# Performance work log

Hardware: AMD Instinct MI355X
Metric: run time of the kernel (lower is better)

The kernel has to match this reference:

```python
"""Hybrid bidirectional encoder trunk: 4 interleaved layers (HGRN2 -> 2-D neighbourhood attention -> MLA -> HGRN2).

Each layer: x += 0.5*SwiGLU(RMSNorm(x)); x += Mixer_(i mod 3)(RMSNorm(x)); x += 0.5*SwiGLU(RMSNorm(x)).
Input x: (BATCH, SEQ, D_MODEL) float32. Output: (BATCH, SEQ, D_MODEL).
"""
import jax, jax.numpy as jnp
from jax import lax
import numpy as np

D_MODEL = 1024
BATCH = 8
SEQ = 4096
DEPTH = 4

N_MIXERS = 3
GRID_W = 64
D_FF = 2816
NORM_EPS = 1e-6
HG_HEADS = 8
HG_DK = D_MODEL // HG_HEADS
HG_DV = D_MODEL // HG_HEADS
HG_CHUNK = 16
NA_HEADS = 16
NA_HEAD_DIM = D_MODEL // NA_HEADS
NA_WIN_R = 8
NA_WIN_C = 16
MLA_HEADS = 16
MLA_Q_LORA = 768
MLA_KV_LORA = 256
MLA_NOPE = 64
MLA_ROPE = 32
MLA_V = 64
ROPE_THETA = 10000.0
Q_BLOCK = 128
N_A = (DEPTH + 2) // 3
N_B = (DEPTH + 1) // 3
N_C = DEPTH // 3
NEG_INF = -1e30


def _rms_norm(x, g):
    xf = x.astype(jnp.float32)
    y = xf * lax.rsqrt(jnp.mean(xf * xf, axis=-1, keepdims=True) + NORM_EPS)
    return (y * g.astype(jnp.float32)).astype(x.dtype)


def _swiglu(x, w_gu, w_down):
    g, u = jnp.split(x @ w_gu, 2, axis=-1)
    return (jax.nn.silu(g) * u) @ w_down


def _rope(x, pos):
    half = x.shape[-1] // 2
    inv_freq = ROPE_THETA ** (-jnp.arange(half, dtype=jnp.float32) / half)
    ang = pos.astype(jnp.float32)[:, None] * inv_freq[None, :]
    cos = jnp.cos(ang)[:, None, :]
    sin = jnp.sin(ang)[:, None, :]
    xf = x.astype(jnp.float32)
    x1, x2 = xf[..., :half], xf[..., half:]
    return jnp.concatenate([x1 * cos - x2 * sin, x2 * cos + x1 * sin], axis=-1).astype(x.dtype)


def _gla_chunk_scan(q, k, v, logf):
    H, T, dk = q.shape
    dv = v.shape[-1]
    n = T // HG_CHUNK
    q = q.reshape(H, n, HG_CHUNK, dk)
    k = k.reshape(H, n, HG_CHUNK, dk)
    v = v.reshape(H, n, HG_CHUNK, dv)
    b = jnp.cumsum(logf.reshape(H, n, HG_CHUNK, dk), axis=2)
    tri = np.tril(np.ones((HG_CHUNK, HG_CHUNK), dtype=bool))[:, :, None]
    diff = b[:, :, :, None, :] - b[:, :, None, :, :]
    decay = jnp.where(tri, jnp.exp(jnp.where(tri, diff, 0.0)), 0.0)
    attn = jnp.einsum('hntd,hntsd,hnsd->hnts', q, decay, k)
    o_intra = jnp.einsum('hnts,hnsv->hntv', attn, v)
    b_last = b[:, :, -1, :]
    q_inter = q * jnp.exp(b)
    k_inter = k * jnp.exp(b_last[:, :, None, :] - b)
    chunk_kv = jnp.einsum('hncd,hncv->hndv', k_inter, v)

    def step(state, inp):
        q_c, dl, kv_c = inp
        o_c = jnp.einsum('hcd,hdv->hcv', q_c, state)
        state = jnp.exp(dl)[..., None] * state + kv_c
        return state, o_c

    s0 = jnp.zeros((H, dk, dv), q.dtype)
    _, o_inter = lax.scan(step, s0, (q_inter.transpose(1, 0, 2, 3), b_last.transpose(1, 0, 2), chunk_kv.transpose(1, 0, 2, 3)))
    o = o_intra + o_inter.transpose(1, 0, 2, 3)
    return o.reshape(H, T, dv)


def _hgrn2_mixer(h, w_in, g_norm, w_out, lb):
    B, T, _ = h.shape
    q, zf, zb, i, g = jnp.split(h @ w_in, 5, axis=-1)

    def to_heads(t, d):
        return t.reshape(B, T, HG_HEADS, d).transpose(0, 2, 1, 3).astype(jnp.float32)

    lbh = lb.astype(jnp.float32).reshape(HG_HEADS, 1, HG_DK)
    log_lb = jnp.log(lbh)
    log_1m_lb = jnp.log1p(-lbh)

    def forget(z):
        logf = jnp.logaddexp(log_lb, log_1m_lb + jax.nn.log_sigmoid(to_heads(z, HG_DK)))
        return 1.0 - jnp.exp(logf), logf

    k_f, logf_f = forget(zf)
    k_b, logf_b = forget(zb)
    qh = to_heads(q, HG_DK) * (HG_DK ** -0.5)
    vh = to_heads(i, HG_DV)

    def per_seq(a):
        q_s, kf_s, lf_s, kb_s, lbw_s, v_s = a
        fwd = _gla_chunk_scan(q_s, kf_s, v_s, lf_s)
        bwd = _gla_chunk_scan(q_s[:, ::-1], kb_s[:, ::-1], v_s[:, ::-1], lbw_s[:, ::-1])[:, ::-1]
        return fwd + bwd

    o = lax.map(per_seq, (qh, k_f, logf_f, k_b, logf_b, vh))
    o = o.transpose(0, 2, 1, 3)
    gh = g.reshape(B, T, HG_HEADS, HG_DV).astype(jnp.float32)
    o = _rms_norm(o, g_norm) * jax.nn.silu(gh)
    return o.reshape(B, T, D_MODEL).astype(h.dtype) @ w_out


def _na_mixer(h, w_in, q_norm, k_norm, rpb, w_out):
    B, T, _ = h.shape
    rows = T // GRID_W
    win_r = min(NA_WIN_R, rows)
    q, k, v = jnp.split(h @ w_in, 3, axis=-1)
    shp = (B, rows, GRID_W, NA_HEADS, NA_HEAD_DIM)
    q = _rms_norm(q.reshape(shp), q_norm)
    k = _rms_norm(k.reshape(shp), k_norm)
    v = v.reshape(shp)
    cols = np.arange(GRID_W)
    col_start = np.clip(cols - NA_WIN_C // 2, 0, GRID_W - NA_WIN_C)
    col_mask = (cols[None, :] >= col_start[:, None]) & (cols[None, :] < col_start[:, None] + NA_WIN_C)
    col_off = np.clip(cols[None, :] - cols[:, None] + NA_WIN_C - 1, 0, 2 * NA_WIN_C - 2)
    rpb_cols = rpb.astype(jnp.float32)[:, :, col_off]
    scale = NA_HEAD_DIM ** -0.5

    def attend_row(r):
        r0 = jnp.clip(r - win_r // 2, 0, rows - win_r)
        q_r = lax.dynamic_index_in_dim(q, r, axis=1, keepdims=False)
        k_blk = lax.dynamic_slice_in_dim(k, r0, win_r, axis=1)
        v_blk = lax.dynamic_slice_in_dim(v, r0, win_r, axis=1)
        s = jnp.einsum('bqhd,brkhd->bhqrk', q_r, k_blk).astype(jnp.float32) * scale
        row_off = r0 + jnp.arange(win_r) - r + NA_WIN_R - 1
        bias = jnp.take(rpb_cols, row_off, axis=1).transpose(0, 2, 1, 3)
        s = jnp.where(col_mask[:, None, :], s + bias, NEG_INF)
        p = jax.nn.softmax(s.reshape(B, NA_HEADS, GRID_W, win_r * GRID_W), axis=-1)
        p = p.reshape(B, NA_HEADS, GRID_W, win_r, GRID_W).astype(v.dtype)
        return jnp.einsum('bhqrk,brkhd->bqhd', p, v_blk)

    o = lax.map(attend_row, jnp.arange(rows))
    o = o.transpose(1, 0, 2, 3, 4).reshape(B, T, D_MODEL)
    return o @ w_out


def _dense_attention_blocks(q, k, v):
    B, T, H, dqk = q.shape
    n_blk = T // Q_BLOCK
    scale = dqk ** -0.5
    q_blocks = q.reshape(B, n_blk, Q_BLOCK, H, dqk).transpose(1, 0, 2, 3, 4)

    def attend(q_b):
        s = jnp.einsum('bqhd,bkhd->bhqk', q_b, k).astype(jnp.float32) * scale
        p = jax.nn.softmax(s, axis=-1).astype(v.dtype)
        return jnp.einsum('bhqk,bkhd->bqhd', p, v)

    o = lax.map(attend, q_blocks)
    return o.transpose(1, 0, 2, 3, 4).reshape(B, T, H * v.shape[-1])


def _mla_mixer(h, w_in, q_a_norm, w_uq, kv_a_norm, w_ukv, q_norm, k_norm, w_out):
    B, T, _ = h.shape
    c = h @ w_in
    c_q = c[..., :MLA_Q_LORA]
    c_kv = c[..., MLA_Q_LORA:MLA_Q_LORA + MLA_KV_LORA]
    k_rope = c[..., MLA_Q_LORA + MLA_KV_LORA:]
    q = (_rms_norm(c_q, q_a_norm) @ w_uq).reshape(B, T, MLA_HEADS, MLA_NOPE + MLA_ROPE)
    kv = (_rms_norm(c_kv, kv_a_norm) @ w_ukv).reshape(B, T, MLA_HEADS, MLA_NOPE + MLA_V)
    k_rope = jnp.broadcast_to(k_rope[:, :, None, :], (B, T, MLA_HEADS, MLA_ROPE))
    k = jnp.concatenate([kv[..., :MLA_NOPE], k_rope], axis=-1)
    v = kv[..., MLA_NOPE:]
    q = _rms_norm(q, q_norm)
    k = _rms_norm(k, k_norm)
    pos = jnp.arange(T)
    q = jnp.concatenate([q[..., :MLA_NOPE], _rope(q[..., MLA_NOPE:], pos)], axis=-1)
    k = jnp.concatenate([k[..., :MLA_NOPE], _rope(k[..., MLA_NOPE:], pos)], axis=-1)
    return _dense_attention_blocks(q, k, v) @ w_out


def setup_inputs(seed: int = 0) -> dict:
    key = jax.random.key(seed)
    ks = iter(jax.random.split(key, 32))

    def nrm(shape, scale):
        return jax.random.normal(next(ks), shape, jnp.float32) * scale

    def gain(shape):
        return 1.0 + nrm(shape, 0.02)

    D = D_MODEL
    qk_dim = MLA_NOPE + MLA_ROPE
    return {
        'x': nrm((BATCH, SEQ, D), 1.0),
        'ffn1_norm': gain((DEPTH, D)),
        'ffn1_w_gu': nrm((DEPTH, D, 2 * D_FF), D ** -0.5),
        'ffn1_w_down': nrm((DEPTH, D_FF, D), D_FF ** -0.5),
        'mix_norm': gain((DEPTH, D)),
        'ffn2_norm': gain((DEPTH, D)),
        'ffn2_w_gu': nrm((DEPTH, D, 2 * D_FF), D ** -0.5),
        'ffn2_w_down': nrm((DEPTH, D_FF, D), D_FF ** -0.5),
        'hg_lb_logits': nrm((DEPTH, HG_HEADS * HG_DK), 0.5),
        'hg_w_in': nrm((N_A, D, 5 * D), D ** -0.5),
        'hg_g_norm': gain((N_A, HG_DV)),
        'hg_w_out': nrm((N_A, D, D), D ** -0.5),
        'na_w_in': nrm((N_B, D, 3 * D), D ** -0.5),
        'na_q_norm': gain((N_B, NA_HEAD_DIM)),
        'na_k_norm': gain((N_B, NA_HEAD_DIM)),
        'na_rpb': nrm((N_B, NA_HEADS, 2 * NA_WIN_R - 1, 2 * NA_WIN_C - 1), 0.2),
        'na_w_out': nrm((N_B, D, D), D ** -0.5),
        'mla_w_in': nrm((N_C, D, MLA_Q_LORA + MLA_KV_LORA + MLA_ROPE), D ** -0.5),
        'mla_q_a_norm': gain((N_C, MLA_Q_LORA)),
        'mla_w_uq': nrm((N_C, MLA_Q_LORA, MLA_HEADS * qk_dim), MLA_Q_LORA ** -0.5),
        'mla_kv_a_norm': gain((N_C, MLA_KV_LORA)),
        'mla_w_ukv': nrm((N_C, MLA_KV_LORA, MLA_HEADS * (MLA_NOPE + MLA_V)), MLA_KV_LORA ** -0.5),
        'mla_q_norm': gain((N_C, qk_dim)),
        'mla_k_norm': gain((N_C, qk_dim)),
        'mla_w_out': nrm((N_C, MLA_HEADS * MLA_V, D), (MLA_HEADS * MLA_V) ** -0.5),
    }


def reference(x, ffn1_norm, ffn1_w_gu, ffn1_w_down, mix_norm, ffn2_norm, ffn2_w_gu, ffn2_w_down,
              hg_lb_logits, hg_w_in, hg_g_norm, hg_w_out,
              na_w_in, na_q_norm, na_k_norm, na_rpb, na_w_out,
              mla_w_in, mla_q_a_norm, mla_w_uq, mla_kv_a_norm, mla_w_ukv, mla_q_norm, mla_k_norm, mla_w_out):
    gam = jnp.cumsum(jax.nn.softmax(hg_lb_logits.astype(jnp.float32), axis=0), axis=0)
    lb_all = gam - gam[0:1]
    ia = ib = ic = 0
    for layer in range(DEPTH):
        x = x + 0.5 * _swiglu(_rms_norm(x, ffn1_norm[layer]), ffn1_w_gu[layer], ffn1_w_down[layer])
        h = _rms_norm(x, mix_norm[layer])
        kind = layer % N_MIXERS
        if kind == 0:
            y = _hgrn2_mixer(h, hg_w_in[ia], hg_g_norm[ia], hg_w_out[ia], lb_all[layer])
            ia += 1
        elif kind == 1:
            y = _na_mixer(h, na_w_in[ib], na_q_norm[ib], na_k_norm[ib], na_rpb[ib], na_w_out[ib])
            ib += 1
        else:
            y = _mla_mixer(h, mla_w_in[ic], mla_q_a_norm[ic], mla_w_uq[ic], mla_kv_a_norm[ic], mla_w_ukv[ic],
                           mla_q_norm[ic], mla_k_norm[ic], mla_w_out[ic])
            ic += 1
        x = x + y
        x = x + 0.5 * _swiglu(_rms_norm(x, ffn2_norm[layer]), ffn2_w_gu[layer], ffn2_w_down[layer])
    return x
```

## Files before the change

### kernel.hip

```cpp
#include <hip/hip_runtime.h>
#include <hip/hip_cooperative_groups.h>
#include <cstdio>
#include <cstdint>
namespace cg = cooperative_groups;

#ifndef MULTI_LAUNCH
#define MULTI_LAUNCH 0
#endif

typedef unsigned short u16;
typedef unsigned int u32;
using bf16x8 = __attribute__((ext_vector_type(8))) short;
using bf16x4 = __attribute__((ext_vector_type(4))) short;
using f32x4 = __attribute__((ext_vector_type(4))) float;
using u32x2 = __attribute__((ext_vector_type(2))) unsigned int;
using u32x4 = __attribute__((ext_vector_type(4))) unsigned int;

#define DI __device__ __forceinline__
#define MFMA32(a, b, c) __builtin_amdgcn_mfma_f32_16x16x32_bf16((a), (b), (c), 0, 0, 0)

constexpr int MTOK = 32768;
constexpr float EPS = 1e-6f;
constexpr float LOG2E = 1.4426950408889634f;

// ... 20 lines not shown
};

DI u32 f2bf(float x) { u32 u = __float_as_uint(x); u += 0x7fffu + ((u >> 16) & 1u); return u >> 16; }
typedef __bf16 bf16v2 __attribute__((ext_vector_type(2)));
typedef float f32v2 __attribute__((ext_vector_type(2)));
DI u32 pack2(float a, float b) { f32v2 v = {a, b}; bf16v2 r = __builtin_convertvector(v, bf16v2); return __builtin_bit_cast(u32, r); }
DI float bflo(u32 w) { return __uint_as_float(w << 16); }
DI float bfhi(u32 w) { return __uint_as_float(w & 0xffff0000u); }
DI float bfget(const u32x4& v, int e) { u32 w = v[e >> 1]; return (e & 1) ? bfhi(w) : bflo(w); }
DI u32x2 pack4(const f32x4& v) { u32x2 r; r[0] = pack2(v[0], v[1]); r[1] = pack2(v[2], v[3]); return r; }
DI bf16x8 pack8(const f32x4& a, const f32x4& b) {
  u32x4 r; r[0] = pack2(a[0], a[1]); r[1] = pack2(a[2], a[3]); r[2] = pack2(b[0], b[1]); r[3] = pack2(b[2], b[3]);
  return __builtin_bit_cast(bf16x8, r);
}
DI bf16x8 cat4(const bf16x4& lo, const bf16x4& hi) { return __builtin_shufflevector(lo, hi, 0, 1, 2, 3, 4, 5, 6, 7); }
DI float wave_sum(float v) {
#pragma unroll
  for (int o = 32; o > 0; o >>= 1) v += __shfl_xor(v, o);
  return v;
}
DI float sigmoidf_(float z) { return __builtin_amdgcn_rcpf(1.f + __expf(-z)); }
DI float siluf_(float z) { return z * __builtin_amdgcn_rcpf(1.f + __expf(-z)); }
DI int otid() { int t = threadIdx.x; asm volatile("" : "+v"(t)); return t; }
DI int vtid() { return otid() & 255; }
DI int vbid() { return blockIdx.x * 2 + (otid() >> 8); }
DI int vgrid() { return gridDim.x * 2; }
DI f32x4 zero4() { f32x4 z = {0.f, 0.f, 0.f, 0.f}; return z; }

DI void init_tables(const Params& p) {
  float* LB = (float*)(p.ws + OFF_TAB); float* RC = LB + 4096; float* RS = RC + 65536;
  const int gt = vbid() * 256 + vtid(), gs = vgrid() * 256;
  for (int c = gt; c < 1024; c += gs) {
    float l0 = p.hg_lb_logits[c], l1 = p.hg_lb_logits[1024 + c], l2 = p.hg_lb_logits[2048 + c], l3 = p.hg_lb_logits[3072 + c];
    float mx = fmaxf(fmaxf(l0, l1), fmaxf(l2, l3));
    float e0 = expf(l0 - mx), e1 = expf(l1 - mx), e2 = expf(l2 - mx), e3 = expf(l3 - mx);
    float inv = 1.f / (e0 + e1 + e2 + e3);
    LB[c] = 0.f; LB[1024 + c] = e1 * inv; LB[2048 + c] = (e1 + e2) * inv; LB[3072 + c] = (e1 + e2 + e3) * inv;
  }
// ... 89 lines not shown
        ss = wave_sum(ss);
        const float rstd = rsqrtf(ss * (1.f / 1024.f) + EPS);
#pragma unroll
        for (int i = 0; i < 4; ++i) {
          f32x4 y = v[j][i] * rstd * g[i];
          *(u32x2*)(dst + (size_t)rj * 1024 + i * 256 + lane * 4) = pack4(y);
          if (copy_dst) *(f32x4*)(copy_dst + (size_t)rj * 1024 + i * 256 + lane * 4) = v[j][i];
        }
      }
    }
  }
}

#define GLDS16(gp, lp) __builtin_amdgcn_global_load_lds((const unsigned*)(gp), (unsigned*)(lp), 16, 0, 0)

constexpr int G_STAGE = 32768, G_WOFF = 16384, G_NS = 4, G_MT = 8;

template <class Epi>
DI void gemm_phase(const u16* __restrict__ A, int lda, const u16* __restrict__ W, int K, int Mrows, int Ncols, const Epi& epi, char* smem) {
  const int mtn = Mrows >> 8, ntn = Ncols >> 8;
  const int ntiles = mtn * ntn, nk = K >> 5;
  constexpr int GM = 16;
  const int bid = blockIdx.x, gsz = gridDim.x;
  const int my_tiles = bid < ntiles ? (ntiles - bid + gsz - 1) / gsz : 0;
  const int total = my_tiles * nk;
  if (total > 0) {
    const int tid = otid(), lane = tid & 63, wid = tid >> 6;
    const int wm = wid >> 2, wn = wid & 3, fr = lane & 15, fq = lane >> 4;
    f32x4 acc[4][G_MT];
#pragma unroll
    for (int i = 0; i < 4; ++i)
#pragma unroll
      for (int j = 0; j < G_MT; ++j) acc[i][j] = zero4();
    const int lrow = tid >> 2, lc = (tid & 3) ^ ((tid >> 4) & 3);
    char* sdst = smem + tid * 16;
    const int ro = (fq ^ (fr >> 2)) * 16;
    const char* sa_rd = smem + (wm * 128 + fr) * 64 + ro;
    const char* sw_rd = smem + G_WOFF + (wn * 64 + fr) * 64 + ro;
    int ij = 0, ik = 0;
    const u16 *ga, *gw;
    {
      const int tile = bid, group = tile / (GM * ntn), rem = tile % (GM * ntn);
      const int mt = group * GM + (rem % GM), nt = rem / GM;
      ga = A + ((size_t)mt * 256 + lrow) * lda + lc * 8; gw = W + ((size_t)nt * 256 + lrow) * K + lc * 8;
    }
    __builtin_amdgcn_s_barrier();
    asm volatile("" ::: "memory");
#define G_ADV() do { if (++ik == nk) { ik = 0; ++ij; if (ij < my_tiles) { \
        const int tile = bid + ij * gsz, group = tile / (GM * ntn), rem = tile % (GM * ntn); \
        const int mt = group * GM + (rem % GM), nt = rem / GM; \
        ga = A + ((size_t)mt * 256 + lrow) * lda + lc * 8; gw = W + ((size_t)nt * 256 + lrow) * K + lc * 8; } } } while (0)
#define G_ISSUE(SLOT) do { \
      const int k0_ = ik << 5; char* sd_ = sdst + (SLOT) * G_STAGE; \
      GLDS16(ga + k0_, sd_); GLDS16(ga + (size_t)128 * lda + k0_, sd_ + 8192); \
      GLDS16(gw + k0_, sd_ + G_WOFF); GLDS16(gw + (size_t)128 * K + k0_, sd_ + G_WOFF + 8192); \
      G_ADV(); } while (0)
    G_ISSUE(0);
    if (total > 1) G_ISSUE(1);
    if (total > 2) G_ISSUE(2);
    int slot = 0, ck = 0, cj = 0;
    for (int step = 0; step < total; ++step) {
      const int remn = total - 1 - step;
      if (remn >= 2) asm volatile("s_waitcnt vmcnt(8)" ::: "memory");
      else if (remn == 1) asm volatile("s_waitcnt vmcnt(4)" ::: "memory");
      else asm volatile("s_waitcnt vmcnt(0)" ::: "memory");
      __builtin_amdgcn_s_barrier();
      asm volatile("" ::: "memory");
      const bool doiss = step + 3 < total;
      int isl = slot + 3; if (isl >= G_NS) isl -= G_NS;
      char* sd2 = sdst + isl * G_STAGE;
      const int k02 = ik << 5;
      const int cur = slot * G_STAGE;
      bf16x8 af[G_MT], wf[4];
#pragma unroll
      for (int i = 0; i < 4; ++i) wf[i] = *(const bf16x8*)(sw_rd + cur + i * 1024);
#pragma unroll
      for (int i = 0; i < 4; ++i) af[i] = *(const bf16x8*)(sa_rd + cur + i * 1024);
      if (doiss) { GLDS16(ga + k02, sd2); GLDS16(ga + (size_t)128 * lda + k02, sd2 + 8192); }
      __builtin_amdgcn_sched_barrier(0);
      acc[0][0] = MFMA32(wf[0], af[0], acc[0][0]);
      __builtin_amdgcn_sched_barrier(0);
#pragma unroll
      for (int i = 4; i < G_MT; ++i) af[i] = *(const bf16x8*)(sa_rd + cur + i * 1024);
      __builtin_amdgcn_sched_barrier(0);
#pragma unroll
      for (int mt = 0; mt < 4; ++mt)
#pragma unroll
        for (int nt = 0; nt < 4; ++nt) if (mt + nt > 0) acc[nt][mt] = MFMA32(wf[nt], af[mt], acc[nt][mt]);
      __builtin_amdgcn_sched_barrier(0);
      if (doiss) { GLDS16(gw + k02, sd2 + G_WOFF); GLDS16(gw + (size_t)128 * K + k02, sd2 + G_WOFF + 8192); }
      __builtin_amdgcn_sched_barrier(0);
#pragma unroll
      for (int mt = 4; mt < G_MT; ++mt)
#pragma unroll
        for (int nt = 0; nt < 4; ++nt) acc[nt][mt] = MFMA32(wf[nt], af[mt], acc[nt][mt]);
      if (doiss) G_ADV();
      if (++slot == G_NS) slot = 0;
      if (++ck == nk) {
        const int tile = bid + cj * gsz, group = tile / (GM * ntn), rem = tile % (GM * ntn);
        const int mt = group * GM + (rem % GM), nt = rem / GM;
        epi(acc, mt * 256 + wm * 128, nt * 256 + wn * 64, fr, fq);
#pragma unroll
        for (int i = 0; i < 4; ++i)
#pragma unroll
          for (int j = 0; j < G_MT; ++j) acc[i][j] = zero4();
        ck = 0; ++cj;
      }
    }
#undef G_ISSUE
#undef G_ADV
  }
  __syncthreads();
}

struct EpiSwiglu {
  u16* act;
  DI void operator()(f32x4 (&acc)[4][G_MT], int mb, int nb, int fr, int fq) const {
#pragma unroll
    for (int mt = 0; mt < G_MT; ++mt) {
      const int m = mb + mt * 16 + fr;
#pragma unroll
      for (int np = 0; np < 2; ++np) {
        const f32x4 g = acc[2 * np][mt], u = acc[2 * np + 1][mt];
        f32x4 r;
#pragma unroll
        for (int j = 0; j < 4; ++j) r[j] = siluf_(g[j]) * u[j];
// ... 72 lines not shown
  u16 *Q, *K, *VT; const float *qn, *kn;
  DI void operator()(f32x4 (&acc)[4][G_MT], int mb, int nb, int fr, int fq) const {
    const int seg = nb >> 10, h = (nb & 1023) >> 6;
    if (seg < 2) {
      u16* dst = seg == 0 ? Q : K;
      const float* gn = seg == 0 ? qn : kn;
      const float sc = seg == 0 ? 0.125f * LOG2E : 1.f;
#pragma unroll
      for (int mt = 0; mt < G_MT; ++mt) {
        const int m = mb + mt * 16 + fr;
        float ss = 0.f;
#pragma unroll
        for (int nt = 0; nt < 4; ++nt)
#pragma unroll
          for (int j = 0; j < 4; ++j) ss += acc[nt][mt][j] * acc[nt][mt][j];
        ss += __shfl_xor(ss, 16); ss += __shfl_xor(ss, 32);
        const float rstd = rsqrtf(ss * (1.f / 64.f) + EPS) * sc;
#pragma unroll
        for (int nt = 0; nt < 4; ++nt) {
          const int d = nt * 16 + fq * 4;
          const f32x4 g4 = *(const f32x4*)(gn + d);
          f32x4 r = acc[nt][mt] * rstd * g4;
          *(u32x2*)(dst + (size_t)m * 1024 + h * 64 + d) = pack4(r);
        }
      }
    } else {
#pragma unroll
      for (int mt = 0; mt < G_MT; ++mt) {
        const int m = mb + mt * 16 + fr;
        const int b = m >> 12, t = m & 4095;
#pragma unroll
// ... 267 lines not shown
          ra[j][half] = *(const u32x4*)(hb.OI + g + half * 8); rf[j][half] = *(const u32x4*)(hb.OF + g + half * 8);
          rb[j][half] = *(const u32x4*)(hb.OB + g + half * 8); rg[j][half] = *(const u32x4*)(hb.G + g + half * 8);
        }
      }
    }
#pragma unroll
    for (int j = 0; j < 2; ++j) {
      const int rj = row + j * stride;
      if (rj < rows) {
        const size_t g = (size_t)rj * 1024 + h * 128 + c16;
        float o[16]; float ss = 0.f;
#pragma unroll
        for (int half = 0; half < 2; ++half)
#pragma unroll
          for (int e = 0; e < 8; ++e) { float v = bfget(ra[j][half], e) + bfget(rf[j][half], e) + bfget(rb[j][half], e); o[half * 8 + e] = v; ss += v * v; }
        ss += __shfl_xor(ss, 1); ss += __shfl_xor(ss, 2); ss += __shfl_xor(ss, 4);
        const float rstd = rsqrtf(ss * (1.f / 128.f) + EPS);
#pragma unroll
        for (int half = 0; half < 2; ++half) {
          u32x4 r;
#pragma unroll
          for (int e2 = 0; e2 < 4; ++e2) {
            const int e = half * 8 + 2 * e2;
            r[e2] = pack2(o[e] * rstd * gn[e >> 2][e & 3] * bfget(rg[j][half], 2 * e2), o[e + 1] * rstd * gn[(e + 1) >> 2][(e + 1) & 3] * bfget(rg[j][half], 2 * e2 + 1));
          }
          *(u32x4*)(hb.Y + g + half * 8) = r;
        }
      }
    }
  }
}
// ... 22 lines not shown
  float mx = -1e30f;
#pragma unroll
  for (int kr = 0; kr < 8; ++kr) {
    const float* rp = rpb + (h * 15 + (r0 + kr - r + 7)) * 31;
#pragma unroll
    for (int hf = 0; hf < 2; ++hf)
#pragma unroll
      for (int j = 0; j < 4; ++j) {
        const int kc = cw0 + hf * 16 + fq * 4 + j;
        const bool valid = (kc >= cs) && (kc < cs + 16);
        const int ci = min(max(kc - qc + 15, 0), 30);
        const float v = valid ? s[kr][hf][j] + rp[ci] * LOG2E : -1e30f;
        s[kr][hf][j] = v; mx = fmaxf(mx, v);
      }
  }
  mx = fmaxf(mx, __shfl_xor(mx, 16)); mx = fmaxf(mx, __shfl_xor(mx, 32));
  float l = 0.f;
#pragma unroll
  for (int kr = 0; kr < 8; ++kr)
#pragma unroll
    for (int hf = 0; hf < 2; ++hf)
#pragma unroll
      for (int j = 0; j < 4; ++j) { const float pv = __builtin_amdgcn_exp2f(s[kr][hf][j] - mx); s[kr][hf][j] = pv; l += pv; }
  l += __shfl_xor(l, 16); l += __shfl_xor(l, 32);
  f32x4 o[4];
#pragma unroll
  for (int dt = 0; dt < 4; ++dt) o[dt] = zero4();
#pragma unroll
  for (int kr = 0; kr < 8; ++kr) {
    const bf16x8 pp = pack8(s[kr][0], s[kr][1]);
#pragma unroll
    for (int dt = 0; dt < 4; ++dt) {
      const u16* vp = VT + ((size_t)((b * 16 + h) * 64 + dt * 16 + fr)) * 4096 + (r0 + kr) * 64 + cw0 + fq * 4;
      const bf16x8 vf = cat4(*(const bf16x4*)vp, *(const bf16x4*)(vp + 16));
      o[dt] = MFMA32(vf, pp, o[dt]);
    }
  }
  const float inv = 1.f / l;
#pragma unroll
// ... 55 lines not shown
        ra[0] = bflo(a2[0]); ra[1] = bfhi(a2[0]); ra[2] = bflo(a2[1]); ra[3] = bfhi(a2[1]);
        rb[0] = bflo(b2[0]); rb[1] = bfhi(b2[0]); rb[2] = bflo(b2[1]); rb[3] = bfhi(b2[1]);
      } else {
        const u16* kp = KVRAW + (size_t)m * 2048 + h * 128 + sub * 16;
        const u32x4 w0 = *(const u32x4*)kp, w1 = *(const u32x4*)(kp + 8);
#pragma unroll
        for (int e = 0; e < 8; ++e) { nope[e] = bfget(w0, e); nope[8 + e] = bfget(w1, e); }
        ra = *(const f32x4*)(KROPE + (size_t)m * 32 + sub * 4);
        rb = *(const f32x4*)(KROPE + (size_t)m * 32 + 16 + sub * 4);
      }
      float ss = 0.f;
#pragma unroll
      for (int e = 0; e < 16; ++e) ss += nope[e] * nope[e];
#pragma unroll
      for (int e = 0; e < 4; ++e) ss += ra[e] * ra[e] + rb[e] * rb[e];
      ss += __shfl_xor(ss, 1); ss += __shfl_xor(ss, 2);
      const float rstd = rsqrtf(ss * (1.f / 96.f) + EPS) * (which == 0 ? QS : 1.f);
      u32x4 o0, o1;
#pragma unroll
      for (int e2 = 0; e2 < 4; ++e2) {
        o0[e2] = pack2(nope[2 * e2] * rstd * gn[sub * 16 + 2 * e2], nope[2 * e2 + 1] * rstd * gn[sub * 16 + 2 * e2 + 1]);
        o1[e2] = pack2(nope[8 + 2 * e2] * rstd * gn[sub * 16 + 8 + 2 * e2], nope[9 + 2 * e2] * rstd * gn[sub * 16 + 9 + 2 * e2]);
      }
      f32x4 oa, ob;
#pragma unroll
      for (int e = 0; e < 4; ++e) {
        const float a = ra[e] * rstd * gn[64 + sub * 4 + e], bq = rb[e] * rstd * gn[80 + sub * 4 + e];
        oa[e] = a * cs[e] - bq * sn[e];
        ob[e] = bq * cs[e] + a * sn[e];
      }
      *(u32x4*)(dstp + sub * 16) = o0; *(u32x4*)(dstp + sub * 16 + 8) = o1;
// ... 101 lines not shown
      }
      bf16x8 pp[4];
      {
        float lm[4]; bool need = false;
#pragma unroll
        for (int qt = 0; qt < 4; ++qt) {
          const float m0 = fmaxf(fmaxf(s[0][qt][0], s[0][qt][1]), fmaxf(s[0][qt][2], s[0][qt][3]));
          const float m1 = fmaxf(fmaxf(s[1][qt][0], s[1][qt][1]), fmaxf(s[1][qt][2], s[1][qt][3]));
          lm[qt] = fmaxf(m0, m1);
          need = need || (lm[qt] > mrun[qt] + 8.f);
        }
        if (__any(need)) {
#pragma unroll
          for (int qt = 0; qt < 4; ++qt) {
            float mx = lm[qt];
            mx = fmaxf(mx, __shfl_xor(mx, 16)); mx = fmaxf(mx, __shfl_xor(mx, 32));
            const float mnew = fmaxf(mrun[qt], mx);
            const float alpha = __builtin_amdgcn_exp2f(mrun[qt] - mnew);
            mrun[qt] = mnew;
            lrun[qt] *= alpha;
#pragma unroll
            for (int dt = 0; dt < 4; ++dt) o[dt][qt] = o[dt][qt] * alpha;
          }
        }
#pragma unroll
        for (int qt = 0; qt < 4; ++qt) {
          const float mr = mrun[qt];
          float ps = 0.f;
#pragma unroll
          for (int kl = 0; kl < 2; ++kl)
#pragma unroll
// ... 9 lines not shown
#pragma unroll
        for (int qt = 0; qt < 4; ++qt) o[dt][qt] = MFMA32(vf, pp[qt], o[dt][qt]);
      }
    }
    if (kt + 1 < 64) {
#pragma unroll
      for (int i = 0; i < 3; ++i) *(u32x4*)(smem + nxt + ks_off[i]) = rk[i];
#pragma unroll
      for (int i = 0; i < 2; ++i) *(u32x4*)(smem + nxt + vs_off[i]) = rv[i];
    }
    __syncthreads();
  }
#pragma unroll
  for (int qt = 0; qt < 4; ++qt) {
    float l = lrun[qt];
    l += __shfl_xor(l, 16); l += __shfl_xor(l, 32);
    const float inv = 1.f / l;
    const size_t tq = (size_t)b * 4096 + qb * 256 + wid * 64 + qt * 16 + fr;
#pragma unroll
    for (int dt = 0; dt < 4; ++dt) *(u32x2*)(O + tq * 1024 + h * 64 + dt * 16 + fq * 4) = pack4(o[dt][qt] * inv);
  }
}

#define XB_TMO      128
#define XB_XCNT(j)  (256  + 64 * (j))
#define XB_XSUB(j)  (1280 + 64 * (j))
#define XB_XGEN(j)  (2304 + 64 * (j))
#define XB_TOP      3328
#define XB_TOPGEN   3392
#define XCD_BAR_WORDS 3456
#define XB_SPIN_CAP (1u << 22)
// ... 5 lines not shown

DI void xcd_barrier_complete(unsigned* bar, unsigned x, unsigned& nloc, unsigned& nx) {
  const unsigned G = gridDim.x;
  unsigned sum, cnt, mine, sp = 0u;
  for (;;) {
    sum = 0u; cnt = 0u; mine = 0u;
#pragma unroll
    for (unsigned j = 0; j < 16; ++j) { const unsigned c = xb_ld(&bar[XB_XCNT(j)]); sum += c; cnt += (c > 0u) ? 1u : 0u; mine = (j == x) ? c : mine; }
    if (sum == G) break;
    __builtin_amdgcn_s_sleep(1);
    if ((++sp & 255u) == 0u) { if (xb_ld(&bar[XB_TMO])) break; if (sp > XB_SPIN_CAP) { atomicAdd(&bar[XB_TMO], 1u); break; } }
  }
  nloc = mine > 0u ? mine : 1u; nx = cnt > 0u ? cnt : 1u;
}

DI void xcd_barrier(unsigned* bar, volatile unsigned* st) {
  asm volatile("s_waitcnt vmcnt(0)" ::: "memory");
  __syncthreads();
  if (threadIdx.x == 0) {
    __builtin_amdgcn_s_waitcnt(0);
    const unsigned x = xb_xcc_id();
    unsigned nloc = st[0], nx = st[1];
    if (nloc == 0u) { xcd_barrier_complete(bar, x, nloc, nx); st[0] = nloc; st[1] = nx; }
    const unsigned old = xb_add(&bar[XB_XSUB(x)], 1u);
    const unsigned gen = old / nloc;
    if (old + 1u == (gen + 1u) * nloc) {
      __builtin_amdgcn_fence(__ATOMIC_RELEASE, "agent");
      asm volatile("s_waitcnt vmcnt(0)" ::: "memory");
      const unsigned og = xb_add(&bar[XB_TOP], 1u);
      const unsigned tg = og / nx;
      if (og + 1u == (tg + 1u) * nx) xb_add(&bar[XB_TOPGEN], 1u);
// ... 10 lines not shown
  __syncthreads();
}

#ifndef ENMASK
#define ENMASK 0xffffffffu
#endif
#define EN(i) ((ENMASK >> (i)) & 1u)
#ifndef DUPMASK
#define DUPMASK 0u
#endif
#define DUP(i) ((DUPMASK >> (i)) & 1u)
#ifndef BAR2
#define BAR2 0
#endif
#define PHASE_BEGIN(i) if (EN(i) && pc >= p.lo && pc < p.hi) for (int rep_ = 0; rep_ < 1 + (int)DUP(i); ++rep_) {
#define PHASE_END } { if (pc >= p.lo && pc + 1 < p.hi) { if (pc == p.lo) grid.sync(); else { xcd_barrier(bar, st); if (BAR2) xcd_barrier(bar, st); } } ++pc; }

__global__ void __launch_bounds__(512) mega(Params p) {
  __shared__ __attribute__((aligned(16))) char smem[147456 + 16];
  cg::grid_group grid = cg::this_grid();
  int pc = 0;
  char* ws = p.ws;
  unsigned* bar = (unsigned*)(ws + OFF_BAR);
  volatile unsigned* st = (volatile unsigned*)(smem + 147456);
  char* vsmem = smem + (otid() >> 8) * 73728;
  if (threadIdx.x == 0) { st[0] = 0u; st[1] = 0u; (void)xb_add(&bar[XB_XCNT(xb_xcc_id())], 1u); }
  __syncthreads();
  u16* H = (u16*)(ws + OFF_H);
  char* R = ws + OFF_R;
  const float* LB = (const float*)(ws + OFF_TAB);
  const float* RC = LB + 4096; const float* RS = RC + 65536;
  for (int layer = 0; layer < 4; ++layer) {
    const int kind = layer % 3, mi = layer / 3;
    for (int stage = 0; stage < 3; ++stage) {
      if (stage != 1) {
        const float* ng = (stage == 0 ? p.ffn1_norm : p.ffn2_norm) + layer * 1024;
        const u16* wgu = (const u16*)(ws + (stage == 0 ? OFF_WGU1 : OFF_WGU2));
        const u16* wdn = (const u16*)(ws + (stage == 0 ? OFF_WDN1 : OFF_WDN2));
        u16* ACT = (u16*)R;
        PHASE_BEGIN(0)
          const bool first = (layer == 0 && stage == 0);
          if (stage == 0) { if (layer == 0) init_tables(p); cvt_layer(p, layer, vsmem); }
          norm_phase(first ? p.x : p.X, ng, H, first ? p.X : nullptr, MTOK);
        PHASE_END
        PHASE_BEGIN(1)
          gemm_phase(H, 1024, wgu, 1024, MTOK, 5632, EpiSwiglu{ACT}, smem);
        PHASE_END
        PHASE_BEGIN(2)
          gemm_phase(ACT, 2816, wdn, 2816, MTOK, 1024, EpiResid{p.X, 0.5f}, smem);
        PHASE_END
      } else {
        PHASE_BEGIN(3)
          norm_phase(p.X, p.mix_norm + layer * 1024, H, nullptr, MTOK);
        PHASE_END
        if (kind == 0) {
          constexpr size_t SZ = 32 * MiB;
          HgBufs hb;
          hb.Q = (u16*)(R + 0 * SZ); hb.LFf = (u16*)(R + 1 * SZ); hb.LFb = (u16*)(R + 2 * SZ); hb.V = (u16*)(R + 3 * SZ); hb.G = (u16*)(R + 4 * SZ);
          hb.QIf = (u16*)(R + 5 * SZ); hb.QIb = (u16*)(R + 6 * SZ); hb.KITf = (u16*)(R + 7 * SZ); hb.KITb = (u16*)(R + 8 * SZ);
          hb.VTc = (u16*)(R + 9 * SZ); hb.OI = (u16*)(R + 10 * SZ); hb.OF = hb.Q; hb.OB = hb.LFf; hb.Y = hb.LFb;
          hb.DECf = (float*)(R + 11 * SZ); hb.DECb = (float*)(R + 11 * SZ + 4 * MiB);
          const u16* w_in = (const u16*)(ws + OFF_WMIX); const u16* w_out = (const u16*)(ws + OFF_WMIX + 10485760);
          for (int half = 0; half < 2; ++half) {
            PHASE_BEGIN(4)
              gemm_phase(H + (size_t)half * 16384 * 1024, 1024, w_in, 1024, 16384, 5120, EpiHgIn{hb.Q, hb.LFf, hb.LFb, hb.V, hb.G, LB + layer * 1024}, smem);
            PHASE_END
            PHASE_BEGIN(5)
              hg_prep_phase(hb, vsmem);
            PHASE_END
            PHASE_BEGIN(6)
              hg_scan_phase(hb, vsmem);
            PHASE_END
            PHASE_BEGIN(7)
              hg_combine_phase(hb, p.hg_g_norm + mi * 128, 16384);
            PHASE_END
            PHASE_BEGIN(8)
              gemm_phase(hb.Y, 1024, w_out, 1024, 16384, 1024, EpiResid{p.X + (size_t)half * 16384 * 1024, 1.0f}, smem);
            PHASE_END
          }
        } else if (kind == 1) {
          u16* Qn = (u16*)R; u16* Kn = (u16*)(R + 64 * MiB); u16* VT = (u16*)(R + 128 * MiB); u16* On = (u16*)(R + 192 * MiB);
          const u16* w_in = (const u16*)(ws + OFF_WMIX); const u16* w_out = (const u16*)(ws + OFF_WMIX + 6291456);
          PHASE_BEGIN(9)
            gemm_phase(H, 1024, w_in, 1024, MTOK, 3072, EpiNaIn{Qn, Kn, VT, p.na_q_norm + mi * 64, p.na_k_norm + mi * 64}, smem);
          PHASE_END
          PHASE_BEGIN(10)
// ... 8 lines not shown
          u16* VT = H;
          u16* CRAW = (u16*)R; u16* On = (u16*)R;
          u16* CQN = (u16*)(R + 66 * MiB); u16* CKVN = (u16*)(R + 114 * MiB); u16* Kk = (u16*)(R + 66 * MiB);
          float* KROPE = (float*)(R + 162 * MiB);
          u16* Qq = (u16*)(R + 166 * MiB); u16* KVRAW = (u16*)(R + 262 * MiB);
          const u16* w_in = (const u16*)(ws + OFF_WMIX); const u16* w_uq = (const u16*)(ws + OFF_WMIX + 2621440);
          const u16* w_ukv = (const u16*)(ws + OFF_WMIX + 4980736); const u16* w_out = (const u16*)(ws + OFF_WMIX + 6029312);
          PHASE_BEGIN(12)
            gemm_phase(H, 1024, w_in, 1024, MTOK, 1280, EpiStore{CRAW, 1056, 1056}, smem);
          PHASE_END
          PHASE_BEGIN(13)
            mla_norm_phase(CRAW, p.mla_q_a_norm + mi * 768, p.mla_kv_a_norm + mi * 256, CQN, CKVN, KROPE);
          PHASE_END
          PHASE_BEGIN(14)
            gemm_phase(CQN, 768, w_uq, 768, MTOK, 1536, EpiStore{Qq, 1536, 1536}, smem);
            gemm_phase(CKVN, 256, w_ukv, 256, MTOK, 2048, EpiStore{KVRAW, 2048, 2048}, smem);
          PHASE_END
          PHASE_BEGIN(15)
            mla_prep_phase(Qq, KVRAW, KROPE, Kk, p.mla_q_norm + mi * 96, p.mla_k_norm + mi * 96, RC, RS);
            mla_vt_phase(KVRAW, VT, vsmem);
          PHASE_END
          PHASE_BEGIN(16)
            for (int item = vbid(); item < 2048; item += vgrid()) mla_attn_item(Qq, Kk, VT, On, item, vsmem);
          PHASE_END
          PHASE_BEGIN(17)
            gemm_phase(On, 1024, w_out, 1024, MTOK, 1024, EpiResid{p.X, 1.0f}, smem);
          PHASE_END
        }
      }
    }
  }
}

static int count_phases() {
  int n = 0;
  for (int layer = 0; layer < 4; ++layer) {
    int kind = layer % 3;
    n += 3 + 3 + 1;
    n += kind == 0 ? 10 : kind == 1 ? 3 : 6;
  }
  return n;
}

extern "C" void kernel_launch(void* const* d_in, const int* in_sizes, int n_in, void* d_out, int out_size, void* d_ws, size_t ws_size, hipStream_t stream) {
  if (ws_size < WS_NEED) { fprintf(stderr, "workspace too small: %zu < %zu\n", ws_size, WS_NEED); return; }
  static int grid_blocks = 0;
  if (!grid_blocks) {
    int dev = 0, cus = 0, per_cu = 0;
    hipGetDevice(&dev);
    hipDeviceGetAttribute(&cus, hipDeviceAttributeMultiprocessorCount, dev);
    hipOccupancyMaxActiveBlocksPerMultiprocessor(&per_cu, mega, 512, 0);
    if (per_cu > 1) per_cu = 1;
    grid_blocks = cus * per_cu;
  }
// ... 19 lines not shown
```

Baseline: 11.03 ms.

## Rewrite GEMM phase as 256x256 ping-pong pipeline with scalar-base LDS loads

```diff
diff --git a/kernel.hip b/kernel.hip
--- a/kernel.hip
+++ b/kernel.hip
@@ -58,14 +58,18 @@
   return __builtin_bit_cast(bf16x8, r);
 }
 DI bf16x8 cat4(const bf16x4& lo, const bf16x4& hi) { return __builtin_shufflevector(lo, hi, 0, 1, 2, 3, 4, 5, 6, 7); }
+DI int otid() { int t = threadIdx.x; asm volatile("" : "+v"(t)); return t; }
+DI float sx(float v, int k) {
+  const int l = otid() & 63;
+  return __int_as_float(__builtin_amdgcn_ds_bpermute((l ^ k) << 2, __float_as_int(v)));
+}
 DI float wave_sum(float v) {
 #pragma unroll
-  for (int o = 32; o > 0; o >>= 1) v += __shfl_xor(v, o);
+  for (int o = 32; o > 0; o >>= 1) v += sx(v, o);
   return v;
 }
 DI float sigmoidf_(float z) { return __builtin_amdgcn_rcpf(1.f + __expf(-z)); }
 DI float siluf_(float z) { return z * __builtin_amdgcn_rcpf(1.f + __expf(-z)); }
-DI int otid() { int t = threadIdx.x; asm volatile("" : "+v"(t)); return t; }
 DI int vtid() { return otid() & 255; }
 DI int vbid() { return blockIdx.x * 2 + (otid() >> 8); }
 DI int vgrid() { return gridDim.x * 2; }
@@ -185,102 +189,126 @@
 
 #define GLDS16(gp, lp) __builtin_amdgcn_global_load_lds((const unsigned*)(gp), (unsigned*)(lp), 16, 0, 0)
 
-constexpr int G_STAGE = 32768, G_WOFF = 16384, G_NS = 4, G_MT = 8;
+constexpr int G_MT = 2;
+constexpr int HTB = 16384;
+
+DI const char* uniform_ptr(const void* p) {
+  const unsigned long long v = (unsigned long long)p;
+  const unsigned lo = __builtin_amdgcn_readfirstlane((unsigned)v), hi = __builtin_amdgcn_readfirstlane((unsigned)(v >> 32));
+  return (const char*)(((unsigned long long)hi << 32) | lo);
+}
+DI void glds_sv(const char* sbase, unsigned voff, unsigned ldsaddr) {
+  unsigned keep;
+  asm volatile("s_mov_b32 %0, m0\n\ts_mov_b32 m0, %3\n\ts_nop 0\n\tglobal_load_lds_dwordx4 %1, %2\n\ts_mov_b32 m0, %0"
+               : "=&s"(keep) : "v"(voff), "s"(sbase), "s"(ldsaddr) : "memory");
+}
+DI int lds_byte(int r, int c) {
+  const int st = (r >> 4) * 2 + (c >> 5), rr = r & 15, cc = c & 31, ob = rr * 64 + cc * 2;
+  return st * 1024 + (ob ^ (((ob >> 9) & 1) << 5));
+}
+DI void stage_rc(int b, int& R, int& C) {
+  const int st = b / 1024, sb = b % 1024, swz = sb ^ (((sb >> 9) & 1) << 5);
+  R = (st >> 1) * 16 + swz / 64; C = (st & 1) * 32 + (swz % 64) / 2;
+}
 
 template <class Epi>
-DI void gemm_phase(const u16* __restrict__ A, int lda, const u16* __restrict__ W, int K, int Mrows, int Ncols, const Epi& epi, char* smem) {
+DI void gemm_phase(const u16* __restrict__ Act, int lda, const u16* __restrict__ Wt, int Kc, int Mrows, int Ncols, const Epi& epi, char* smem) {
+  int K = Kc; asm volatile("" : "+s"(K));
   const int mtn = Mrows >> 8, ntn = Ncols >> 8;
-  const int ntiles = mtn * ntn, nk = K >> 5;
+  const int ntiles = mtn * ntn;
   constexpr int GM = 16;
-  const int bid = blockIdx.x, gsz = gridDim.x;
-  const int my_tiles = bid < ntiles ? (ntiles - bid + gsz - 1) / gsz : 0;
-  const int total = my_tiles * nk;
-  if (total > 0) {
-    const int tid = otid(), lane = tid & 63, wid = tid >> 6;
-    const int wm = wid >> 2, wn = wid & 3, fr = lane & 15, fq = lane >> 4;
-    f32x4 acc[4][G_MT];
-#pragma unroll
-    for (int i = 0; i < 4; ++i)
-#pragma unroll
-      for (int j = 0; j < G_MT; ++j) acc[i][j] = zero4();
-    const int lrow = tid >> 2, lc = (tid & 3) ^ ((tid >> 4) & 3);
-    char* sdst = smem + tid * 16;
-    const int ro = (fq ^ (fr >> 2)) * 16;
-    const char* sa_rd = smem + (wm * 128 + fr) * 64 + ro;
-    const char* sw_rd = smem + G_WOFF + (wn * 64 + fr) * 64 + ro;
-    int ij = 0, ik = 0;
-    const u16 *ga, *gw;
+  const int tid = otid(), lane = tid & 63, wid = tid >> 6;
+  const int wr = wid >> 2, wc = wid & 3, fr = lane & 15, fq = lane >> 4;
+  int R0, C0;
+  stage_rc(tid * 16, R0, C0);
+  const unsigned vo0 = (unsigned)(R0 * K + C0) * 2u;
+  const unsigned sl = (unsigned)(size_t)(__attribute__((address_space(3))) char*)smem + __builtin_amdgcn_readfirstlane(tid >> 6) * 1024;
+  const int nt = K >> 6;
+#define SA_(b, h) (((b) * 2 + (h)) * HTB)
+#define SB_(b, h) ((4 + (b) * 2 + (h)) * HTB)
+#define STAGE_(POFF, BASE, br, kt) do { const char* ub_ = uniform_ptr((const char*)(BASE) + ((size_t)(br) * K + (size_t)(kt) * 64) * 2); \
+    glds_sv(ub_, vo0, sl + (POFF)); glds_sv(ub_ + (size_t)K * 128, vo0, sl + (POFF) + 8192); } while (0)
+  const char* la_rd = smem + (((fr * 64 + fq * 16) ^ ((fr >> 3) << 5)) + wr * 8192);
+  const char* lb_rd = smem + (((fr * 64 + fq * 16) ^ ((fr >> 3) << 5)) + wc * 4096 + 65536);
+#define LDA_(dst, b, h) do { _Pragma("unroll") for (int m = 0; m < 4; ++m) _Pragma("unroll") for (int k = 0; k < 2; ++k) \
+    dst[m][k] = *(const bf16x8*)(la_rd + SA_(b, h) + (m * 2 + k) * 1024); } while (0)
+#define LDB_(dst, b, h) do { _Pragma("unroll") for (int n = 0; n < 2; ++n) _Pragma("unroll") for (int k = 0; k < 2; ++k) \
+    dst[n][k] = *(const bf16x8*)(lb_rd + SA_(b, h) + (n * 2 + k) * 1024); } while (0)
+#define MMA_(ai, bj, At, Bt) do { __builtin_amdgcn_s_setprio(1); \
+    _Pragma("unroll") for (int m = 0; m < 4; ++m) _Pragma("unroll") for (int n = 0; n < 2; ++n) _Pragma("unroll") for (int k = 0; k < 2; ++k) \
+      acc[ai][bj][m][n] = MFMA32(At[m][k], Bt[n][k], acc[ai][bj][m][n]); \
+    __builtin_amdgcn_s_setprio(0); } while (0)
+#define WAIT_V(n) asm volatile("s_waitcnt vmcnt(" #n ")" ::: "memory")
+#define WAIT_L(n) asm volatile("s_waitcnt lgkmcnt(" #n ")" ::: "memory")
+#define BAR_ __builtin_amdgcn_s_barrier()
+#define SCHED_ __builtin_amdgcn_sched_barrier(0)
+  for (int tile = blockIdx.x; tile < ntiles; tile += gridDim.x) {
+    const int group = tile / (GM * ntn), rem = tile % (GM * ntn);
+    const int mt_ = group * GM + (rem % GM), nt_ = rem / GM;
+    const u16* A = Wt + (size_t)nt_ * 256 * K;
+    const u16* Bt = Act + (size_t)mt_ * 256 * K;
+    f32x4 acc[2][2][4][2];
+#pragma unroll
+    for (int a_ = 0; a_ < 2; ++a_)
+#pragma unroll
+      for (int b_ = 0; b_ < 2; ++b_)
+#pragma unroll
+        for (int m = 0; m < 4; ++m) { acc[a_][b_][m][0] = zero4(); acc[a_][b_][m][1] = zero4(); }
+    bf16x8 At[4][2], B0[2][2], B1[2][2];
+    STAGE_(SB_(0, 0), Bt, 0, 0); STAGE_(SA_(0, 0), A, 0, 0);
+    STAGE_(SB_(0, 1), Bt, 128, 0); STAGE_(SA_(0, 1), A, 128, 0);
+    if (wr == 1) BAR_;
+    WAIT_V(4); BAR_;
+    STAGE_(SB_(1, 0), Bt, 0, 1); STAGE_(SA_(1, 0), A, 0, 1); STAGE_(SB_(1, 1), Bt, 128, 1);
+    WAIT_V(6); BAR_;
+    for (int t = 0; t < nt - 2; t += 2) {
+      LDB_(B0, 0, 0); SCHED_; LDA_(At, 0, 0); STAGE_(SA_(1, 1), A, 128, t + 1);
+      WAIT_L(8); BAR_; WAIT_L(0); MMA_(0, 0, At, B0); BAR_; SCHED_;
+      LDB_(B1, 0, 1); STAGE_(SB_(0, 0), Bt, 0, t + 2);
+      BAR_; WAIT_L(0); MMA_(0, 1, At, B1); BAR_;
+      LDA_(At, 0, 1); STAGE_(SA_(0, 0), A, 0, t + 2);
+      BAR_; WAIT_L(0); MMA_(1, 0, At, B0); BAR_; SCHED_;
+      STAGE_(SB_(0, 1), Bt, 128, t + 2);
+      WAIT_V(6); BAR_; MMA_(1, 1, At, B1); BAR_;
+      LDB_(B0, 1, 0); SCHED_; LDA_(At, 1, 0); STAGE_(SA_(0, 1), A, 128, t + 2);
+      WAIT_L(8); BAR_; WAIT_L(0); MMA_(0, 0, At, B0); BAR_; SCHED_;
+      LDB_(B1, 1, 1); STAGE_(SB_(1, 0), Bt, 0, t + 3);
+      BAR_; WAIT_L(0); MMA_(0, 1, At, B1); BAR_;
+      LDA_(At, 1, 1); STAGE_(SA_(1, 0), A, 0, t + 3);
+      BAR_; WAIT_L(0); MMA_(1, 0, At, B0); BAR_; SCHED_;
+      STAGE_(SB_(1, 1), Bt, 128, t + 3);
+      WAIT_V(6); BAR_; MMA_(1, 1, At, B1); BAR_;
+    }
     {
-      const int tile = bid, group = tile / (GM * ntn), rem = tile % (GM * ntn);
-      const int mt = group * GM + (rem % GM), nt = rem / GM;
-      ga = A + ((size_t)mt * 256 + lrow) * lda + lc * 8; gw = W + ((size_t)nt * 256 + lrow) * K + lc * 8;
-    }
-    __builtin_amdgcn_s_barrier();
-    asm volatile("" ::: "memory");
-#define G_ADV() do { if (++ik == nk) { ik = 0; ++ij; if (ij < my_tiles) { \
-        const int tile = bid + ij * gsz, group = tile / (GM * ntn), rem = tile % (GM * ntn); \
-        const int mt = group * GM + (rem % GM), nt = rem / GM; \
-        ga = A + ((size_t)mt * 256 + lrow) * lda + lc * 8; gw = W + ((size_t)nt * 256 + lrow) * K + lc * 8; } } } while (0)
-#define G_ISSUE(SLOT) do { \
-      const int k0_ = ik << 5; char* sd_ = sdst + (SLOT) * G_STAGE; \
-      GLDS16(ga + k0_, sd_); GLDS16(ga + (size_t)128 * lda + k0_, sd_ + 8192); \
-      GLDS16(gw + k0_, sd_ + G_WOFF); GLDS16(gw + (size_t)128 * K + k0_, sd_ + G_WOFF + 8192); \
-      G_ADV(); } while (0)
-    G_ISSUE(0);
-    if (total > 1) G_ISSUE(1);
-    if (total > 2) G_ISSUE(2);
-    int slot = 0, ck = 0, cj = 0;
-    for (int step = 0; step < total; ++step) {
-      const int remn = total - 1 - step;
-      if (remn >= 2) asm volatile("s_waitcnt vmcnt(8)" ::: "memory");
-      else if (remn == 1) asm volatile("s_waitcnt vmcnt(4)" ::: "memory");
-      else asm volatile("s_waitcnt vmcnt(0)" ::: "memory");
-      __builtin_amdgcn_s_barrier();
-      asm volatile("" ::: "memory");
-      const bool doiss = step + 3 < total;
-      int isl = slot + 3; if (isl >= G_NS) isl -= G_NS;
-      char* sd2 = sdst + isl * G_STAGE;
-      const int k02 = ik << 5;
-      const int cur = slot * G_STAGE;
-      bf16x8 af[G_MT], wf[4];
-#pragma unroll
-      for (int i = 0; i < 4; ++i) wf[i] = *(const bf16x8*)(sw_rd + cur + i * 1024);
-#pragma unroll
-      for (int i = 0; i < 4; ++i) af[i] = *(const bf16x8*)(sa_rd + cur + i * 1024);
-      if (doiss) { GLDS16(ga + k02, sd2); GLDS16(ga + (size_t)128 * lda + k02, sd2 + 8192); }
-      __builtin_amdgcn_sched_barrier(0);
-      acc[0][0] = MFMA32(wf[0], af[0], acc[0][0]);
-      __builtin_amdgcn_sched_barrier(0);
-#pragma unroll
-      for (int i = 4; i < G_MT; ++i) af[i] = *(const bf16x8*)(sa_rd + cur + i * 1024);
-      __builtin_amdgcn_sched_barrier(0);
-#pragma unroll
-      for (int mt = 0; mt < 4; ++mt)
-#pragma unroll
-        for (int nt = 0; nt < 4; ++nt) if (mt + nt > 0) acc[nt][mt] = MFMA32(wf[nt], af[mt], acc[nt][mt]);
-      __builtin_amdgcn_sched_barrier(0);
-      if (doiss) { GLDS16(gw + k02, sd2 + G_WOFF); GLDS16(gw + (size_t)128 * K + k02, sd2 + G_WOFF + 8192); }
-      __builtin_amdgcn_sched_barrier(0);
-#pragma unroll
-      for (int mt = 4; mt < G_MT; ++mt)
-#pragma unroll
-        for (int nt = 0; nt < 4; ++nt) acc[nt][mt] = MFMA32(wf[nt], af[mt], acc[nt][mt]);
-      if (doiss) G_ADV();
-      if (++slot == G_NS) slot = 0;
-      if (++ck == nk) {
-        const int tile = bid + cj * gsz, group = tile / (GM * ntn), rem = tile % (GM * ntn);
-        const int mt = group * GM + (rem % GM), nt = rem / GM;
-        epi(acc, mt * 256 + wm * 128, nt * 256 + wn * 64, fr, fq);
-#pragma unroll
-        for (int i = 0; i < 4; ++i)
-#pragma unroll
-          for (int j = 0; j < G_MT; ++j) acc[i][j] = zero4();
-        ck = 0; ++cj;
-      }
-    }
-#undef G_ISSUE
-#undef G_ADV
-  }
+      LDB_(B0, 0, 0); LDA_(At, 0, 0); STAGE_(SA_(1, 1), A, 128, nt - 1);
+      BAR_; WAIT_L(0); MMA_(0, 0, At, B0); BAR_;
+      LDB_(B1, 0, 1); BAR_; WAIT_L(0); MMA_(0, 1, At, B1); BAR_;
+      LDA_(At, 0, 1); WAIT_V(4); BAR_; WAIT_L(0); MMA_(1, 0, At, B0); MMA_(1, 1, At, B1); BAR_;
+    }
+    {
+      LDB_(B0, 1, 0); LDA_(At, 1, 0); WAIT_V(2); BAR_; WAIT_L(0); MMA_(0, 0, At, B0); BAR_;
+      LDB_(B1, 1, 1); WAIT_V(0); BAR_; WAIT_L(0); MMA_(0, 1, At, B1); BAR_;
+      LDA_(At, 1, 1); BAR_; WAIT_L(0); MMA_(1, 0, At, B0); MMA_(1, 1, At, B1); BAR_;
+    }
+    if (wr == 0) BAR_;
+    const int t2 = otid();
+    const int fr2 = t2 & 15, fq2 = (t2 >> 4) & 3, wc2 = (t2 >> 6) & 3, wr2 = t2 >> 8;
+#pragma unroll
+    for (int ai = 0; ai < 2; ++ai)
+#pragma unroll
+      for (int bj = 0; bj < 2; ++bj)
+        epi(acc[ai][bj], mt_ * 256 + bj * 128 + wc2 * 32, nt_ * 256 + ai * 128 + wr2 * 64, fr2, fq2);
+  }
+#undef SA_
+#undef SB_
+#undef STAGE_
+#undef LDA_
+#undef LDB_
+#undef MMA_
+#undef WAIT_V
+#undef WAIT_L
+#undef BAR_
+#undef SCHED_
   __syncthreads();
 }
 
@@ -383,7 +411,7 @@
         for (int nt = 0; nt < 4; ++nt)
 #pragma unroll
           for (int j = 0; j < 4; ++j) ss += acc[nt][mt][j] * acc[nt][mt][j];
-        ss += __shfl_xor(ss, 16); ss += __shfl_xor(ss, 32);
+        ss += sx(ss, 16); ss += sx(ss, 32);
         const float rstd = rsqrtf(ss * (1.f / 64.f) + EPS) * sc;
 #pragma unroll
         for (int nt = 0; nt < 4; ++nt) {
@@ -681,7 +709,7 @@
         for (int half = 0; half < 2; ++half)
 #pragma unroll
           for (int e = 0; e < 8; ++e) { float v = bfget(ra[j][half], e) + bfget(rf[j][half], e) + bfget(rb[j][half], e); o[half * 8 + e] = v; ss += v * v; }
-        ss += __shfl_xor(ss, 1); ss += __shfl_xor(ss, 2); ss += __shfl_xor(ss, 4);
+        ss += sx(ss, 1); ss += sx(ss, 2); ss += sx(ss, 4);
         const float rstd = rsqrtf(ss * (1.f / 128.f) + EPS);
 #pragma unroll
         for (int half = 0; half < 2; ++half) {
@@ -734,7 +762,7 @@
         s[kr][hf][j] = v; mx = fmaxf(mx, v);
       }
   }
-  mx = fmaxf(mx, __shfl_xor(mx, 16)); mx = fmaxf(mx, __shfl_xor(mx, 32));
+  mx = fmaxf(mx, sx(mx, 16)); mx = fmaxf(mx, sx(mx, 32));
   float l = 0.f;
 #pragma unroll
   for (int kr = 0; kr < 8; ++kr)
@@ -742,7 +770,7 @@
     for (int hf = 0; hf < 2; ++hf)
 #pragma unroll
       for (int j = 0; j < 4; ++j) { const float pv = __builtin_amdgcn_exp2f(s[kr][hf][j] - mx); s[kr][hf][j] = pv; l += pv; }
-  l += __shfl_xor(l, 16); l += __shfl_xor(l, 32);
+  l += sx(l, 16); l += sx(l, 32);
   f32x4 o[4];
 #pragma unroll
   for (int dt = 0; dt < 4; ++dt) o[dt] = zero4();
@@ -828,7 +856,7 @@
       for (int e = 0; e < 16; ++e) ss += nope[e] * nope[e];
 #pragma unroll
       for (int e = 0; e < 4; ++e) ss += ra[e] * ra[e] + rb[e] * rb[e];
-      ss += __shfl_xor(ss, 1); ss += __shfl_xor(ss, 2);
+      ss += sx(ss, 1); ss += sx(ss, 2);
       const float rstd = rsqrtf(ss * (1.f / 96.f) + EPS) * (which == 0 ? QS : 1.f);
       u32x4 o0, o1;
 #pragma unroll
@@ -960,7 +988,7 @@
 #pragma unroll
           for (int qt = 0; qt < 4; ++qt) {
             float mx = lm[qt];
-            mx = fmaxf(mx, __shfl_xor(mx, 16)); mx = fmaxf(mx, __shfl_xor(mx, 32));
+            mx = fmaxf(mx, sx(mx, 16)); mx = fmaxf(mx, sx(mx, 32));
             const float mnew = fmaxf(mrun[qt], mx);
             const float alpha = __builtin_amdgcn_exp2f(mrun[qt] - mnew);
             mrun[qt] = mnew;
@@ -1000,7 +1028,7 @@
 #pragma unroll
   for (int qt = 0; qt < 4; ++qt) {
     float l = lrun[qt];
-    l += __shfl_xor(l, 16); l += __shfl_xor(l, 32);
+    l += sx(l, 16); l += sx(l, 32);
     const float inv = 1.f / l;
     const size_t tq = (size_t)b * 4096 + qb * 256 + wid * 64 + qt * 16 + fr;
 #pragma unroll
@@ -1036,7 +1064,9 @@
   nloc = mine > 0u ? mine : 1u; nx = cnt > 0u ? cnt : 1u;
 }
 
-DI void xcd_barrier(unsigned* bar, volatile unsigned* st) {
+DI void xcd_barrier(unsigned* bar, char* smem_) {
+  int off_ = 147456; asm volatile("" : "+v"(off_));
+  volatile unsigned* st = (volatile unsigned*)(smem_ + off_);
   asm volatile("s_waitcnt vmcnt(0)" ::: "memory");
   __syncthreads();
   if (threadIdx.x == 0) {
@@ -1077,25 +1107,24 @@
 #define BAR2 0
 #endif
 #define PHASE_BEGIN(i) if (EN(i) && pc >= p.lo && pc < p.hi) for (int rep_ = 0; rep_ < 1 + (int)DUP(i); ++rep_) {
-#define PHASE_END } { if (pc >= p.lo && pc + 1 < p.hi) { if (pc == p.lo) grid.sync(); else { xcd_barrier(bar, st); if (BAR2) xcd_barrier(bar, st); } } ++pc; }
+#define PHASE_END } { if (pc >= p.lo && pc + 1 < p.hi) { if (pc == p.lo) grid.sync(); else { xcd_barrier(bar, smem); if (BAR2) xcd_barrier(bar, smem); } } ++pc; }
 
 __global__ void __launch_bounds__(512) mega(Params p) {
   __shared__ __attribute__((aligned(16))) char smem[147456 + 16];
   cg::grid_group grid = cg::this_grid();
   int pc = 0;
-  char* ws = p.ws;
-  unsigned* bar = (unsigned*)(ws + OFF_BAR);
+  unsigned* bar = (unsigned*)(p.ws + OFF_BAR);
   volatile unsigned* st = (volatile unsigned*)(smem + 147456);
-  char* vsmem = smem + (otid() >> 8) * 73728;
   if (threadIdx.x == 0) { st[0] = 0u; st[1] = 0u; (void)xb_add(&bar[XB_XCNT(xb_xcc_id())], 1u); }
   __syncthreads();
-  u16* H = (u16*)(ws + OFF_H);
-  char* R = ws + OFF_R;
-  const float* LB = (const float*)(ws + OFF_TAB);
-  const float* RC = LB + 4096; const float* RS = RC + 65536;
   for (int layer = 0; layer < 4; ++layer) {
     const int kind = layer % 3, mi = layer / 3;
     for (int stage = 0; stage < 3; ++stage) {
+      char* ws = p.ws; asm volatile("" : "+s"(ws));
+      u16* H = (u16*)(ws + OFF_H);
+      char* R = ws + OFF_R;
+      const float* LB = (const float*)(ws + OFF_TAB);
+      const float* RC = LB + 4096; const float* RS = RC + 65536;
       if (stage != 1) {
         const float* ng = (stage == 0 ? p.ffn1_norm : p.ffn2_norm) + layer * 1024;
         const u16* wgu = (const u16*)(ws + (stage == 0 ? OFF_WGU1 : OFF_WGU2));
@@ -1103,7 +1132,7 @@
         u16* ACT = (u16*)R;
         PHASE_BEGIN(0)
           const bool first = (layer == 0 && stage == 0);
-          if (stage == 0) { if (layer == 0) init_tables(p); cvt_layer(p, layer, vsmem); }
+          if (stage == 0) { if (layer == 0) init_tables(p); cvt_layer(p, layer, (smem + (otid() >> 8) * 73728)); }
           norm_phase(first ? p.x : p.X, ng, H, first ? p.X : nullptr, MTOK);
         PHASE_END
         PHASE_BEGIN(1)
@@ -1129,10 +1158,10 @@
               gemm_phase(H + (size_t)half * 16384 * 1024, 1024, w_in, 1024, 16384, 5120, EpiHgIn{hb.Q, hb.LFf, hb.LFb, hb.V, hb.G, LB + layer * 1024}, smem);
             PHASE_END
             PHASE_BEGIN(5)
-              hg_prep_phase(hb, vsmem);
+              hg_prep_phase(hb, (smem + (otid() >> 8) * 73728));
             PHASE_END
             PHASE_BEGIN(6)
-              hg_scan_phase(hb, vsmem);
+              hg_scan_phase(hb, (smem + (otid() >> 8) * 73728));
             PHASE_END
             PHASE_BEGIN(7)
               hg_combine_phase(hb, p.hg_g_norm + mi * 128, 16384);
@@ -1171,14 +1200,16 @@
           PHASE_END
           PHASE_BEGIN(14)
             gemm_phase(CQN, 768, w_uq, 768, MTOK, 1536, EpiStore{Qq, 1536, 1536}, smem);
+          PHASE_END
+          PHASE_BEGIN(18)
             gemm_phase(CKVN, 256, w_ukv, 256, MTOK, 2048, EpiStore{KVRAW, 2048, 2048}, smem);
           PHASE_END
           PHASE_BEGIN(15)
             mla_prep_phase(Qq, KVRAW, KROPE, Kk, p.mla_q_norm + mi * 96, p.mla_k_norm + mi * 96, RC, RS);
-            mla_vt_phase(KVRAW, VT, vsmem);
+            mla_vt_phase(KVRAW, VT, (smem + (otid() >> 8) * 73728));
           PHASE_END
           PHASE_BEGIN(16)
-            for (int item = vbid(); item < 2048; item += vgrid()) mla_attn_item(Qq, Kk, VT, On, item, vsmem);
+            for (int item = vbid(); item < 2048; item += vgrid()) mla_attn_item(Qq, Kk, VT, On, item, (smem + (otid() >> 8) * 73728));
           PHASE_END
           PHASE_BEGIN(17)
             gemm_phase(On, 1024, w_out, 1024, MTOK, 1024, EpiResid{p.X, 1.0f}, smem);
@@ -1194,7 +1225,7 @@
   for (int layer = 0; layer < 4; ++layer) {
     int kind = layer % 3;
     n += 3 + 3 + 1;
-    n += kind == 0 ? 10 : kind == 1 ? 3 : 6;
+    n += kind == 0 ? 10 : kind == 1 ? 3 : 7;
   }
   return n;
 }
```

Measured after the change: 9.933 ms. 1.11x faster.
